# Kernel tuning notes

Hardware: AMD Instinct MI355X
Metric: run time of the kernel (lower is better)

The kernel has to match this reference:

```python
import jax
import jax.numpy as jnp
from jax import lax

D_MODEL = 2048
BATCH = 2
SEQ = 8192
DEPTH = 2

GRID_W = 64
CTX_LEN = 256
HEAD_DIM = 128
ROPE_BASE = 10000.0
EPS = 1e-6
Q_BLOCK = 128
NEG = -1e30

A_HEADS = 8
A_KV_HEADS = 2
B_HEADS = 8
B_Q_RANK = 512
B_KV_RANK = 512
B_NOPE = 128
B_ROPE = 64
B_V = 128
C_HEADS = 8
C_KV_HEADS = 2
C_WINDOW = 128
D_HEADS = 8
NA_KH = 8
NA_KW = 16

A_IN = (A_HEADS + 2 * A_KV_HEADS) * HEAD_DIM
B_IN = B_Q_RANK + B_KV_RANK + B_ROPE
AB_IN = A_IN + B_IN
AB_MIX = A_HEADS * HEAD_DIM + B_HEADS * B_V
C_IN = (C_HEADS + 2 * C_KV_HEADS) * HEAD_DIM
D_IN = 3 * D_HEADS * HEAD_DIM
CD_IN = C_IN + D_IN
CD_MIX = (C_HEADS + D_HEADS) * HEAD_DIM
D_FF = -(-8 * D_MODEL // (3 * 256)) * 256
N_AB = (DEPTH + 1) // 2
N_CD = DEPTH // 2


def rmsnorm(x, g):
    xf = x.astype(jnp.float32)
    xf = xf * lax.rsqrt(jnp.mean(xf * xf, axis=-1, keepdims=True) + EPS)
    return (xf * g.astype(jnp.float32)).astype(x.dtype)


def modulate(n, shift, scale):
    return n * (1 + scale) + shift


def swiglu(u, wg, wu, wd):
    return (jax.nn.silu(u @ wg) * (u @ wu)) @ wd


def rope_2d(n_tok, dim, dtype):
    t = jnp.arange(n_tok, dtype=jnp.int32)
    row = (t // GRID_W).astype(jnp.float32)
    col = (t % GRID_W).astype(jnp.float32)
    half = dim // 2
    inv_freq = ROPE_BASE ** (-jnp.arange(0, half, 2, dtype=jnp.float32) / half)
    ar = row[:, None] * inv_freq[None, :]
    ac = col[:, None] * inv_freq[None, :]
    ang = jnp.concatenate([ar, ar, ac, ac], axis=-1)
    return jnp.cos(ang).astype(dtype), jnp.sin(ang).astype(dtype)


def apply_rope(x, cos, sin):
    x1, x2, x3, x4 = jnp.split(x, 4, axis=-1)
    rot = jnp.concatenate([-x2, x1, -x4, x3], axis=-1)
    return x * cos[:, None, :] + rot * sin[:, None, :]


def softmax_attend(q, k, v, scale):
    s = jnp.einsum('bqgrd,bkgd->bgrqk', q, k, preferred_element_type=jnp.float32) * scale
    p = jax.nn.softmax(s, axis=-1).astype(v.dtype)
    return jnp.einsum('bgrqk,bkgd->bqgrd', p, v)


def dense_blocked(q, k, v, scale):
    B, L = q.shape[:2]
    nb = L // Q_BLOCK
    qb = jnp.moveaxis(q.reshape((B, nb, Q_BLOCK) + q.shape[2:]), 1, 0)
    ob = lax.map(lambda qi: softmax_attend(qi, k, v, scale), qb)
    return jnp.moveaxis(ob, 0, 1).reshape((B, L) + ob.shape[3:])


def qkv_heads(p, n_q, n_kv, qn, kn):
    B, L = p.shape[:2]
    q, k, v = jnp.split(p, [n_q * HEAD_DIM, (n_q + n_kv) * HEAD_DIM], axis=-1)
    q = rmsnorm(q.reshape(B, L, n_q, HEAD_DIM), qn)
    k = rmsnorm(k.reshape(B, L, n_kv, HEAD_DIM), kn)
    return q, k, v.reshape(B, L, n_kv, HEAD_DIM)


def mixer_a(p_lat, p_ctx, qn, kn, cos, sin, need_ctx):
    B, L = p_lat.shape[:2]
    n_ctx = p_ctx.shape[1]
    R = A_HEADS // A_KV_HEADS
    scale = HEAD_DIM ** -0.5
    qc, kc, vc = qkv_heads(p_ctx, A_HEADS, A_KV_HEADS, qn, kn)
    ql, kl, vl = qkv_heads(p_lat, A_HEADS, A_KV_HEADS, qn, kn)
    ql = apply_rope(ql, cos, sin)
    kl = apply_rope(kl, cos, sin)
    k_all = jnp.concatenate([kc, kl], axis=1)
    v_all = jnp.concatenate([vc, vl], axis=1)
    o_lat = dense_blocked(ql.reshape(B, L, A_KV_HEADS, R, HEAD_DIM), k_all, v_all, scale).reshape(B, L, A_HEADS * HEAD_DIM)
    o_ctx = None
    if need_ctx:
        o_ctx = softmax_attend(qc.reshape(B, n_ctx, A_KV_HEADS, R, HEAD_DIM), kc, vc, scale).reshape(B, n_ctx, A_HEADS * HEAD_DIM)
    return o_lat, o_ctx


def mla_heads(p, qa_n, kva_n, w_uq, w_ukv, rope):
    B, L = p.shape[:2]
    cq, ckv, kr = jnp.split(p, [B_Q_RANK, B_Q_RANK + B_KV_RANK], axis=-1)
    q = (rmsnorm(cq, qa_n) @ w_uq).reshape(B, L, B_HEADS, B_NOPE + B_ROPE)
    kv = (rmsnorm(ckv, kva_n) @ w_ukv).reshape(B, L, B_HEADS, B_NOPE + B_V)
    q_nope, q_rope = jnp.split(q, [B_NOPE], axis=-1)
    k_nope, v = jnp.split(kv, [B_NOPE], axis=-1)
    kr = kr[:, :, None, :]
    if rope is not None:
        q_rope = apply_rope(q_rope, rope[0], rope[1])
        kr = apply_rope(kr, rope[0], rope[1])
    q = jnp.concatenate([q_nope, q_rope], axis=-1)[:, :, :, None, :]
    k = jnp.concatenate([k_nope, jnp.broadcast_to(kr, (B, L, B_HEADS, B_ROPE))], axis=-1)
    return q, k, v


def mixer_b(p_lat, p_ctx, qa_n, kva_n, w_uq, w_ukv, cos, sin, need_ctx):
    B, L = p_lat.shape[:2]
    n_ctx = p_ctx.shape[1]
    scale = (B_NOPE + B_ROPE) ** -0.5
    qc, kc, vc = mla_heads(p_ctx, qa_n, kva_n, w_uq, w_ukv, None)
    ql, kl, vl = mla_heads(p_lat, qa_n, kva_n, w_uq, w_ukv, (cos, sin))
    k_all = jnp.concatenate([kc, kl], axis=1)
    v_all = jnp.concatenate([vc, vl], axis=1)
    o_lat = dense_blocked(ql, k_all, v_all, scale).reshape(B, L, B_HEADS * B_V)
    o_ctx = None
    if need_ctx:
        o_ctx = softmax_attend(qc, kc, vc, scale).reshape(B, n_ctx, B_HEADS * B_V)
    return o_lat, o_ctx


def mixer_c(p_lat, p_ctx, qn, kn, sink, cos, sin, need_ctx):
    B, L = p_lat.shape[:2]
    n_ctx = p_ctx.shape[1]
    G, R = C_KV_HEADS, C_HEADS // C_KV_HEADS
    nb = L // Q_BLOCK
    scale = HEAD_DIM ** -0.5
    sink_gr = sink.reshape(G, R).astype(jnp.float32)
    qc, kc, vc = qkv_heads(p_ctx, C_HEADS, C_KV_HEADS, qn, kn)
    ql, kl, vl = qkv_heads(p_lat, C_HEADS, C_KV_HEADS, qn, kn)
    ql = apply_rope(ql, cos, sin)
    kl = apply_rope(kl, cos, sin)
    qb = ql.reshape(B, nb, Q_BLOCK, G, R, HEAD_DIM)

    def band(t):
        tp = jnp.pad(t, ((0, 0), (Q_BLOCK, Q_BLOCK), (0, 0), (0, 0)))
        tb = tp.reshape(B, nb + 2, Q_BLOCK, G, HEAD_DIM)
        return jnp.concatenate([tb[:, :-2], tb[:, 1:-1], tb[:, 2:]], axis=2)

    kb, vb = band(kl), band(vl)
    n_idx = jnp.arange(nb)[:, None, None]
    qpos = n_idx * Q_BLOCK + jnp.arange(Q_BLOCK)[None, :, None]
    kpos = (n_idx - 1) * Q_BLOCK + jnp.arange(3 * Q_BLOCK)[None, None, :]
    valid = (jnp.abs(kpos - qpos) <= C_WINDOW) & (kpos >= 0) & (kpos < L)
    s_win = jnp.einsum('bnqgrd,bnkgd->bngrqk', qb, kb, preferred_element_type=jnp.float32) * scale
    s_win = jnp.where(valid[None, :, None, None], s_win, NEG)
    s_ctx = jnp.einsum('bnqgrd,bkgd->bngrqk', qb, kc, preferred_element_type=jnp.float32) * scale
    s_sink = jnp.broadcast_to(sink_gr[None, None, :, :, None, None], s_ctx.shape[:-1] + (1,))
    p = jax.nn.softmax(jnp.concatenate([s_ctx, s_win, s_sink], axis=-1), axis=-1).astype(vb.dtype)
    o = (jnp.einsum('bngrqk,bkgd->bnqgrd', p[..., :n_ctx], vc)
         + jnp.einsum('bngrqk,bnkgd->bnqgrd', p[..., n_ctx:n_ctx + 3 * Q_BLOCK], vb))
    o_lat = o.reshape(B, L, C_HEADS * HEAD_DIM)
    o_ctx = None
    if need_ctx:
        qcg = qc.reshape(B, n_ctx, G, R, HEAD_DIM)
        s = jnp.einsum('bqgrd,bkgd->bgrqk', qcg, kc, preferred_element_type=jnp.float32) * scale
        s_sink_c = jnp.broadcast_to(sink_gr[None, :, :, None, None], s.shape[:-1] + (1,))
        pc = jax.nn.softmax(jnp.concatenate([s, s_sink_c], axis=-1), axis=-1)[..., :n_ctx].astype(vc.dtype)
        o_ctx = jnp.einsum('bgrqk,bkgd->bqgrd', pc, vc).reshape(B, n_ctx, C_HEADS * HEAD_DIM)
    return o_lat, o_ctx


def mixer_d(p_lat, p_ctx, qn, kn, rpb, need_ctx):
    B, L = p_lat.shape[:2]
    n_ctx = p_ctx.shape[1]
    rows = L // GRID_W
    kh = min(NA_KH, rows)
    scale = HEAD_DIM ** -0.5
    qc, kc, vc = qkv_heads(p_ctx, D_HEADS, D_HEADS, qn, kn)
    ql, kl, vl = qkv_heads(p_lat, D_HEADS, D_HEADS, qn, kn)
    grid = (B, rows, GRID_W, D_HEADS, HEAD_DIM)
    qg, kg, vg = ql.reshape(grid), kl.reshape(grid), vl.reshape(grid)
    cols = jnp.arange(GRID_W)
    col_start = jnp.clip(cols - NA_KW // 2, 0, GRID_W - NA_KW)
    col_idx = col_start[:, None] + jnp.arange(NA_KW)[None, :]
    bias_cols = rpb[:, :, col_idx - cols[:, None] + NA_KW - 1].astype(jnp.float32)

    def row_block(args):
        qr, r = args
        rs = jnp.clip(r - kh // 2, 0, rows - kh)
        kq = lax.dynamic_slice_in_dim(kg, rs, kh, axis=1)[:, :, col_idx]
        vq = lax.dynamic_slice_in_dim(vg, rs, kh, axis=1)[:, :, col_idx]
        s_nb = jnp.einsum('bchd,bicjhd->bhcij', qr, kq, preferred_element_type=jnp.float32) * scale
        di = rs + jnp.arange(kh) - r
        s_nb = s_nb + jnp.transpose(bias_cols[:, di + NA_KH - 1], (0, 2, 1, 3))[None]
        s_ctx = jnp.einsum('bchd,bkhd->bhck', qr, kc, preferred_element_type=jnp.float32) * scale
        s = jnp.concatenate([s_ctx, s_nb.reshape(B, D_HEADS, GRID_W, kh * NA_KW)], axis=-1)
        p = jax.nn.softmax(s, axis=-1).astype(vq.dtype)
        p_nb = p[..., n_ctx:].reshape(B, D_HEADS, GRID_W, kh, NA_KW)
        return (jnp.einsum('bhck,bkhd->bchd', p[..., :n_ctx], vc)
                + jnp.einsum('bhcij,bicjhd->bchd', p_nb, vq))

    o = lax.map(row_block, (jnp.moveaxis(qg, 1, 0), jnp.arange(rows)))
    o_lat = jnp.moveaxis(o, 0, 1).reshape(B, L, D_HEADS * HEAD_DIM)
    o_ctx = None
    if need_ctx:
        o_ctx = softmax_attend(qc[:, :, :, None, :], kc, vc, scale).reshape(B, n_ctx, D_HEADS * HEAD_DIM)
    return o_lat, o_ctx


def setup_inputs(seed: int = 0) -> dict:
    key = jax.random.key(seed)
    ks = iter(jax.random.split(key, 32))
    f32 = jnp.float32

    def nrm(shape, s=1.0):
        return jax.random.normal(next(ks), shape, f32) * s

    def gain(shape):
        return 1.0 + nrm(shape, 0.02)

    D = D_MODEL
    return {
        'x': nrm((BATCH, SEQ, D)),
        'c': nrm((BATCH, D)),
        'ctx': nrm((BATCH, CTX_LEN, D)),
        'c_ctx': nrm((D,)),
        'w_mod': nrm((DEPTH, D, 6 * D), D ** -0.5),
        'b_mod': nrm((DEPTH, 6 * D), 0.02),
        'g_mix_pre': gain((DEPTH, D)),
        'g_mix_post': gain((DEPTH, D)),
        'g_ffn_pre': gain((DEPTH, D)),
# ... rest of the reference not shown
```

## Files before the change

### kernel.hip

```cpp
#include <hip/hip_runtime.h>
#include <hip/hip_cooperative_groups.h>
#include <cstdio>
#include <cstdint>
namespace cg = cooperative_groups;
__device__ __forceinline__ int fresh_tid(int wave0) { int l; asm volatile("v_mbcnt_lo_u32_b32 %0, -1, 0\n\tv_mbcnt_hi_u32_b32 %0, -1, %0" : "=v"(l)); return wave0 * 64 + l; }
namespace pg8 {
#define PG8_LAS __attribute__((address_space(3)))
typedef unsigned short bf16_t;
typedef short bf16x8 __attribute__((ext_vector_type(8)));
typedef float f32x4 __attribute__((ext_vector_type(4)));
typedef unsigned u32x4 __attribute__((ext_vector_type(4)));
constexpr int BM = 256, BK = 64, HALF = 128, HTB = HALF * BK * 2  , STAGE_BYTES = 8 * HTB, NXCD = 8, WGM = 8;

__host__ __device__ __forceinline__ int lds_byte(int r, int c) { const int st = (r >> 4) * 2 + (c >> 5), rr = r & 15, cc = c & 31, ob = rr * 64 + cc * 2; return st * 1024 + (ob ^ (((ob >> 9) & 1) << 5)); }
__host__ __device__ __forceinline__ void stage_rc(int b, int& R, int& C) { const int st = b / 1024, sb = b % 1024, swz = sb ^ (((sb >> 9) & 1) << 5); R = (st >> 1) * 16 + swz / 64; C = (st & 1) * 32 + (swz % 64) / 2; }
__host__ __device__ __forceinline__ int perm32(int rho) { const int n = rho >> 4, i = rho & 15; return 8 * (i >> 2) + 4 * n + (i & 3); }

struct Unit { int pm, pn; };
struct Gemm { const bf16_t* A; const bf16_t* Bt; int M, N, K, lda, ldb, nNr; };
__host__ __device__ __forceinline__ Gemm mk_gemm(const bf16_t* A, const bf16_t* Bt, int M, int N, int K, int lda) { Gemm g; g.A = A; g.Bt = Bt; g.M = M; g.N = N; g.K = K; g.lda = lda; g.ldb = K; g.nNr = N / BM; return g; }

struct StaticOrder {
    int nM, nN, nwg, G, c;
    __host__ __device__ void init(int M, int N, int G_, int c_) { nM = M / BM; nN = N / BM; nwg = nM * nN; G = G_; c = c_; }
// ... 190 lines not shown
#undef PG8_LDB
#undef PG8_MMA
#undef PG8_WAIT_V
#undef PG8_WAIT_L
#undef PG8_BAR
#undef PG8_SCHED
}
}
namespace att {
typedef unsigned short bf16;
typedef short bf16x8 __attribute__((ext_vector_type(8)));
typedef short s16x4 __attribute__((ext_vector_type(4)));
typedef float f32x16 __attribute__((ext_vector_type(16)));
typedef unsigned u32x4 __attribute__((ext_vector_type(4)));
constexpr int NW = 8, QBLK = 32, KVBLK = 64;
constexpr int SHM_V = KVBLK * 128 * 2;
#define SBAR() __builtin_amdgcn_sched_barrier(0)
__device__ __forceinline__ int crow(int r, int hi) { return (r & 3) + 8 * (r >> 2) + 4 * hi; }
__device__ __forceinline__ unsigned cvtpk(float lo, float hi) { unsigned r; asm volatile("v_cvt_pk_bf16_f32 %0, %1, %2" : "=v"(r) : "v"(lo), "v"(hi)); return r; }

struct Args {
  const bf16* Q; const bf16* K; const bf16* K2; const bf16* V; bf16* O;
  int ldq, ldk, ldk2, ldv, ldo;
  int NT, nctx, ctx_row0, lat_row0;
  float C, thr_raw;
  int qpos0, kpos0;
  float sink_l2;
  int r0, klo;
  const float* rpb; float inv_scale;
  const float* qgain;
  int qrope_t0;
};

__device__ __forceinline__ void partialSM(f32x16& p0, f32x16& p1, float& m_reg, float& mn, float& alpha, const float C, const float thr_raw) {
  float pmax = p0[0];
#pragma unroll
  for (int r = 1; r < 16; ++r) pmax = fmaxf(pmax, p0[r]);
#pragma unroll
  for (int r = 0; r < 16; ++r) pmax = fmaxf(pmax, p1[r]);
  { auto rr = __builtin_amdgcn_permlane32_swap(__float_as_uint(pmax), __float_as_uint(pmax), false, false);
    pmax = fmaxf(__uint_as_float(rr[0]), __uint_as_float(rr[1])); }
  if (__builtin_expect(__all(pmax - m_reg <= thr_raw), 1)) { mn = m_reg; alpha = 1.f; }
  else { mn = fmaxf(m_reg, pmax); alpha = __builtin_amdgcn_exp2f((m_reg - mn) * C); m_reg = mn; }
  const float mnC = -mn * C;
#pragma unroll
  for (int r = 0; r < 16; ++r) p0[r] = fmaf(p0[r], C, mnC);
#pragma unroll
  for (int r = 0; r < 16; ++r) p1[r] = fmaf(p1[r], C, mnC);
#pragma unroll
  for (int r = 0; r < 16; ++r) p0[r] = __builtin_amdgcn_exp2f(p0[r]);
}
__device__ __forceinline__ void finishSM(f32x16& p0, f32x16& p1, float alpha, float& l_reg, bf16x8& pa0, bf16x8& pa1, bf16x8& pa2, bf16x8& pa3) {
#pragma unroll
  for (int r = 0; r < 16; ++r) p1[r] = __builtin_amdgcn_exp2f(p1[r]);
  float ps = 0;
#pragma unroll
  for (int r = 0; r < 16; ++r) ps += p0[r];
#pragma unroll
  for (int r = 0; r < 16; ++r) ps += p1[r];
  { auto rr = __builtin_amdgcn_permlane32_swap(__float_as_uint(ps), __float_as_uint(ps), false, false);
    ps = __uint_as_float(rr[0]) + __uint_as_float(rr[1]); }
  l_reg = l_reg * alpha + ps;
#define PK4(P, BASE, OUT) do { unsigned a0 = cvtpk(P[BASE + 0], P[BASE + 1]), a1 = cvtpk(P[BASE + 2], P[BASE + 3]);   \
    unsigned b0 = cvtpk(P[BASE + 4], P[BASE + 5]), b1 = cvtpk(P[BASE + 6], P[BASE + 7]);                              \
    auto r0 = __builtin_amdgcn_permlane32_swap(a0, b0, false, false); auto r1 = __builtin_amdgcn_permlane32_swap(a1, b1, false, false); \
    u32x4 w = {r0[0], r1[0], r0[1], r1[1]}; OUT = *reinterpret_cast<bf16x8*>(&w); } while (0)
  PK4(p0, 0, pa0); PK4(p0, 8, pa1); PK4(p1, 0, pa2); PK4(p1, 8, pa3);
#undef PK4
}
template <int DQ> __device__ __forceinline__ int kswz(int row, int colB) { return row * (DQ * 2) + (colB ^ ((row & 7) << 4)); }
typedef const __attribute__((address_space(3))) bf16x8* lds_b128_ptr;
template <int DQ> __device__ __forceinline__ void qkt(f32x16& p0, f32x16& p1, const int (&kx)[4], int koff, const bf16x8* qr) {
  p0 = f32x16{}; p1 = f32x16{};
  lds_b128_ptr k0 = (lds_b128_ptr)(unsigned)(kx[0] + koff), k1 = (lds_b128_ptr)(unsigned)(kx[1] + koff), k2 = (lds_b128_ptr)(unsigned)(kx[2] + koff), k3 = (lds_b128_ptr)(unsigned)(kx[3] + koff);
#pragma unroll
  for (int d0 = 0; d0 < DQ / 16; ++d0) { lds_b128_ptr kp = (d0 & 3) == 0 ? k0 : (d0 & 3) == 1 ? k1 : (d0 & 3) == 2 ? k2 : k3;
    const bf16x8 b0 = kp[(d0 >> 2) * 8];
    const bf16x8 b1 = kp[(d0 >> 2) * 8 + 32 * DQ * 2 / 16];
    p0 = __builtin_amdgcn_mfma_f32_32x32x16_bf16(b0, qr[d0], p0, 0, 0, 0);
    p1 = __builtin_amdgcn_mfma_f32_32x32x16_bf16(b1, qr[d0], p1, 0, 0, 0); }
}
__device__ __forceinline__ int v_st(int k, int c) { const int kk = (k & ~0xC) | ((k & 4) << 1) | ((k & 8) >> 1); return ((kk >> 3) * 4 + (c >> 5)) * 512 + ((kk & 7) * 32 + (c & 31)) * 2; }
__device__ __forceinline__ int v_rd_base(int lane) { return ((lane & 3) << 3) | (((lane >> 2) & 3) << 6) | (((lane >> 4) & 1) << 5) | (((lane >> 5) & 1) << 8); }
constexpr int v_rd_off(int d0, int ks, int half) { return d0 * 512 + ks * 4096 + half * 2048; }
template <int OFF> __device__ __forceinline__ s16x4 tr_read(int vb) {
  s16x4 r; asm volatile("ds_read_b64_tr_b16 %0, %1 offset:%2" : "=&v"(r) : "v"(vb), "i"(OFF) : "memory"); return r;
}
template <int D0> __device__ __forceinline__ void pv_one(f32x16& od, int vb, bf16x8 pa0, bf16x8 pa1, bf16x8 pa2, bf16x8 pa3) {
  const s16x4 l0 = tr_read<v_rd_off(D0, 0, 0)>(vb), h0 = tr_read<v_rd_off(D0, 0, 1)>(vb), l1 = tr_read<v_rd_off(D0, 1, 0)>(vb), h1 = tr_read<v_rd_off(D0, 1, 1)>(vb);
  const s16x4 l2 = tr_read<v_rd_off(D0, 2, 0)>(vb), h2 = tr_read<v_rd_off(D0, 2, 1)>(vb), l3 = tr_read<v_rd_off(D0, 3, 0)>(vb), h3 = tr_read<v_rd_off(D0, 3, 1)>(vb);
  asm volatile("s_waitcnt lgkmcnt(0)" ::: "memory"); SBAR();
#define PK(L, H) (bf16x8){L[0], L[1], L[2], L[3], H[0], H[1], H[2], H[3]}
  od = __builtin_amdgcn_mfma_f32_32x32x16_bf16(pa0, PK(l0, h0), od, 0, 0, 0);
  od = __builtin_amdgcn_mfma_f32_32x32x16_bf16(pa1, PK(l1, h1), od, 0, 0, 0);
  od = __builtin_amdgcn_mfma_f32_32x32x16_bf16(pa2, PK(l2, h2), od, 0, 0, 0);
  od = __builtin_amdgcn_mfma_f32_32x32x16_bf16(pa3, PK(l3, h3), od, 0, 0, 0);
#undef PK
}
__device__ __forceinline__ void pv_d0(f32x16* o, int vb, bf16x8 pa0, bf16x8 pa1, bf16x8 pa2, bf16x8 pa3) {
  pv_one<0>(o[0], vb, pa0, pa1, pa2, pa3); pv_one<1>(o[1], vb, pa0, pa1, pa2, pa3); pv_one<2>(o[2], vb, pa0, pa1, pa2, pa3); pv_one<3>(o[3], vb, pa0, pa1, pa2, pa3);
}
template <int MODE> __device__ __forceinline__ void maskf(f32x16& p0, f32x16& p1, int t, const Args& a, int wid, int r32, int hi, const float* bias_lds) {
  if constexpr (MODE == 0) { return; }
  else {
    if (t < a.nctx) return;
    if constexpr (MODE == 1) {
      const int kb = a.kpos0 + (t - a.nctx) * 64, qw = a.qpos0 + wid * 32;
      if (kb + 63 - qw <= 128 && qw + 31 - kb <= 128) return;
      const int q = qw + r32;
#pragma unroll
      for (int r = 0; r < 16; ++r) { const int d0 = kb + crow(r, hi) - q, d1 = d0 + 32;
        if (d0 > 128 || d0 < -128) p0[r] = -1e30f;
        if (d1 > 128 || d1 < -128) p1[r] = -1e30f; }
    } else {
      const int kr = a.klo + (t - a.nctx), rq = a.r0 + (wid >> 1);
      const int rs = min(max(rq - 4, 0), 120);
      if (kr < rs || kr >= rs + 8) {
#pragma unroll
        for (int r = 0; r < 16; ++r) { p0[r] = -1e30f; p1[r] = -1e30f; }
        return; }
      const int c = (wid & 1) * 32 + r32, cs = min(max(c - 8, 0), 48);
      int cb = 4 * hi - c + 63, vb = 4 * hi - cs;
      asm volatile("" : "+v"(cb), "+v"(vb));
      const float* bp = bias_lds + (kr - rq + 7) * 128 + cb;
#pragma unroll
      for (int r = 0; r < 16; ++r) { const int k0 = (r & 3) + 8 * (r >> 2), k1 = k0 + 32;
        const float b0 = bp[k0], b1 = bp[k1];
        p0[r] = ((unsigned)(k0 + vb) < 16u) ? fmaf(b0, a.inv_scale, p0[r]) : -1e30f;
        p1[r] = ((unsigned)(k1 + vb) < 16u) ? fmaf(b1, a.inv_scale, p1[r]) : -1e30f;
        if ((r & 3) == 3) SBAR(); }
    }
  }
}

template <int DQ, int MODE>
__device__ __forceinline__ void attn_unit(const Args& a, char* lds, const int wave0) {
  constexpr int SHM_K = KVBLK * DQ * 2, NQ = DQ / 16, OFF_K = 3 * SHM_V, OFF_WS = OFF_K + 2 * SHM_K;
  const int tid = fresh_tid(wave0), wid = tid >> 6, lane = tid & 63, r32 = lane & 31, hi = lane >> 5;
  char* V_lds = lds; char* K_lds = lds + OFF_K;
  float* ws = (float*)(lds + OFF_WS) + wid * 64; float* li_l = ws; float* al_l = ws + 32;
  float* bias_l = (float*)(lds + OFF_WS + 2048);
  if constexpr (MODE == 2) { if (tid < 465) bias_l[(tid / 31) * 128 + 48 + (tid % 31)] = a.rpb[tid]; }
  float m_reg = -1e30f, l_reg = 0; f32x16 o[4] = {}; bf16x8 qr[NQ];
  const float C = a.C, thr_raw = a.thr_raw;
  const bf16* Qw = a.Q + (long)(wid * QBLK + r32) * a.ldq + hi * 8;
#pragma unroll
  for (int d0 = 0; d0 < NQ; ++d0) qr[d0] = *reinterpret_cast<const bf16x8*>(Qw + d0 * 16);
  if constexpr (DQ == 128) {
    if (a.qgain) { float xf[8][8]; float ss = 0.f;
#pragma unroll
      for (int d0 = 0; d0 < 8; ++d0)
#pragma unroll
        for (int e = 0; e < 8; ++e) { xf[d0][e] = __uint_as_float(((unsigned)(unsigned short)qr[d0][e]) << 16); ss += xf[d0][e] * xf[d0][e]; }
      { auto rr = __builtin_amdgcn_permlane32_swap(__float_as_uint(ss), __float_as_uint(ss), false, false); ss = __uint_as_float(rr[0]) + __uint_as_float(rr[1]); }
      const float rstd = rsqrtf(ss * (1.0f / 128.0f) + 1e-6f);
#pragma unroll
      for (int d0 = 0; d0 < 8; ++d0) { const float* gp = a.qgain + d0 * 16 + hi * 8;
#pragma unroll
        for (int e = 0; e < 8; ++e) xf[d0][e] = xf[d0][e] * rstd * gp[e]; }
      if (a.qrope_t0 >= 0) { const int t = a.qrope_t0 + wid * QBLK + r32; const float prow = (float)(t >> 6), pcol = (float)(t & 63);
#pragma unroll
        for (int half = 0; half < 2; ++half)
#pragma unroll
          for (int blk = 0; blk < 2; ++blk)
#pragma unroll
            for (int e = 0; e < 8; ++e) { const int j = blk * 16 + hi * 8 + e, da = 4 * half + blk, db = da + 2;
              const float inv_freq = __builtin_amdgcn_exp2f(-(float)j * (13.287712379549449f / 32.0f)); float rev = (half ? pcol : prow) * inv_freq * 0.15915494309189535f; rev -= rintf(rev);
              const float sn = __builtin_amdgcn_sinf(rev), cs = __builtin_amdgcn_cosf(rev);
              const float x = xf[da][e], y = xf[db][e]; xf[da][e] = x * cs - y * sn; xf[db][e] = y * cs + x * sn; } }
#pragma unroll
      for (int d0 = 0; d0 < 8; ++d0) { bf16x8 w;
#pragma unroll
        for (int e = 0; e < 8; ++e) { unsigned u = __float_as_uint(xf[d0][e]); u = (u + 0x7fffu + ((u >> 16) & 1u)) >> 16; w[e] = (short)u; }
        qr[d0] = w; } } }
  if constexpr (DQ == 192) {
    if (a.qrope_t0 >= 0) { const int t = a.qrope_t0 + wid * QBLK + r32; const float prow = (float)(t >> 6), pcol = (float)(t & 63);
#pragma unroll
      for (int half = 0; half < 2; ++half) { bf16x8 xa = qr[8 + 2 * half], xb = qr[9 + 2 * half]; const float pos = half ? pcol : prow;
#pragma unroll
        for (int e = 0; e < 8; ++e) { const int j = hi * 8 + e;
          const float inv_freq = __builtin_amdgcn_exp2f(-(float)j * (13.287712379549449f / 16.0f)); float rev = pos * inv_freq * 0.15915494309189535f; rev -= rintf(rev);
          const float sn = __builtin_amdgcn_sinf(rev), cs = __builtin_amdgcn_cosf(rev);
          const float x = __uint_as_float(((unsigned)(unsigned short)xa[e]) << 16), y = __uint_as_float(((unsigned)(unsigned short)xb[e]) << 16);
          const float nx = x * cs - y * sn, ny = y * cs + x * sn; unsigned ux = __float_as_uint(nx), uy = __float_as_uint(ny);
          ux = (ux + 0x7fffu + ((ux >> 16) & 1u)) >> 16; uy = (uy + 0x7fffu + ((uy >> 16) & 1u)) >> 16; xa[e] = (short)ux; xb[e] = (short)uy; }
        qr[8 + 2 * half] = xa; qr[9 + 2 * half] = xb; } } }
  const int vb0 = (int)(uintptr_t)V_lds + v_rd_base(lane);
  int kx[4];
#pragma unroll
  for (int q = 0; q < 4; ++q) kx[q] = (int)(uintptr_t)K_lds + r32 * (DQ * 2) + ((q * 32 + hi * 16) ^ ((r32 & 7) << 4));
  constexpr int KP = DQ / 64;
  int koff[KP]; bool kk2[KP]; int voff[2];
#pragma unroll
  for (int i = 0; i < KP; ++i) { const int q = (wid * KP + i) * 64 + lane, row = q / (DQ / 8), cs = q % (DQ / 8), c = cs ^ (row & 7);
    kk2[i] = (DQ == 192) && c >= 16; koff[i] = kk2[i] ? row * a.ldk2 + (c - 16) * 8 : row * a.ldk + c * 8; }
#pragma unroll
  for (int i = 0; i < 2; ++i) { const int q = (wid * 2 + i) * 64 + lane, sub = q >> 5, within = q & 31, kk = (sub >> 2) * 8 + (within >> 2), c = (sub & 3) * 32 + (within & 3) * 8;
    const int k = (kk & ~0xC) | ((kk & 4) << 1) | ((kk & 8) >> 1); voff[i] = k * a.ldv + c; }
  const unsigned kdst0 = (unsigned)(uintptr_t)K_lds + (unsigned)(wid * KP) * 1024u, vdst0 = (unsigned)(uintptr_t)V_lds + (unsigned)(wid * 2) * 1024u;
#define KROW(t) ((t) < a.nctx ? a.ctx_row0 + 64 * (t) : a.lat_row0 + 64 * ((t) - a.nctx))
#define GLDS16(gsrc, ldst) do { unsigned keep_; asm volatile("s_mov_b32 %0, m0\n\ts_mov_b32 m0, %2\n\ts_nop 0\n\tglobal_load_lds_dwordx4 %1, off\n\ts_mov_b32 m0, %0" : "=&s"(keep_) : "v"(gsrc), "s"(ldst) : "memory"); } while (0)
#define DMA(t) do { const long kr_ = KROW(t); const unsigned kd_ = (unsigned)__builtin_amdgcn_readfirstlane((int)(kdst0 + (unsigned)(((t) & 1) * SHM_K))), vd_ = (unsigned)__builtin_amdgcn_readfirstlane((int)(vdst0 + (unsigned)(((t) % 3) * SHM_V))); \
    const bf16* vp_ = a.V + kr_ * a.ldv; const bf16* kp_ = a.K + kr_ * a.ldk; const bf16* kp2_ = (DQ == 192) ? a.K2 + kr_ * a.ldk2 : kp_; \
    _Pragma("unroll") for (int i_ = 0; i_ < KP; ++i_) { const bf16* g_ = ((DQ == 192) && kk2[i_] ? kp2_ : kp_) + koff[i_]; GLDS16(g_, kd_ + (unsigned)i_ * 1024u); } \
    _Pragma("unroll") for (int i_ = 0; i_ < 2; ++i_) GLDS16(vp_ + voff[i_], vd_ + (unsigned)i_ * 1024u); } while (0)
#define WAIT_BAR() asm volatile("s_waitcnt vmcnt(0) lgkmcnt(0)\n\ts_barrier" ::: "memory")
#define RESC(al) do { if (__any((al) < 1.f)) { if (hi == 0) al_l[r32] = (al); asm volatile("s_waitcnt lgkmcnt(0)" ::: "memory"); \
    _Pragma("unroll") for (int d = 0; d < 4; ++d) _Pragma("unroll") for (int r = 0; r < 16; ++r) o[d][r] *= al_l[crow(r, hi)]; } } while (0)
  f32x16 pA0, pA1, pB0, pB1; float mnA, mnB, alA, alB; bf16x8 pa0, pa1, pa2, pa3; const int NT = a.NT;
#define STEP(j, PN0, PN1, MNN, ALN, PP0, PP1, ALP) do { const int j_ = (j); \
    WAIT_BAR();                            \
    if (j_ + 1 < NT) DMA(j_ + 1);          \
    SBAR(); qkt<DQ>(PN0, PN1, kx, (j_ & 1) * SHM_K, qr); maskf<MODE>(PN0, PN1, j_, a, wid, r32, hi, bias_l); \
    finishSM(PP0, PP1, ALP, l_reg, pa0, pa1, pa2, pa3); SBAR(); \
    pv_d0(o, vb0 + ((j_ - 1) % 3) * SHM_V, pa0, pa1, pa2, pa3); partialSM(PN0, PN1, m_reg, MNN, ALN, C, thr_raw); \
    RESC(ALN); } while (0)
  DMA(0); DMA(1);
  WAIT_BAR();
  qkt<DQ>(pA0, pA1, kx, 0, qr); maskf<MODE>(pA0, pA1, 0, a, wid, r32, hi, bias_l); partialSM(pA0, pA1, m_reg, mnA, alA, C, thr_raw);
  for (int j = 1; j + 1 < NT; j += 2) {
    STEP(j, pB0, pB1, mnB, alB, pA0, pA1, alA);
    STEP(j + 1, pA0, pA1, mnA, alA, pB0, pB1, alB);
  }
  STEP(NT - 1, pB0, pB1, mnB, alB, pA0, pA1, alA);
  finishSM(pB0, pB1, alB, l_reg, pa0, pa1, pa2, pa3); SBAR();
  pv_d0(o, vb0 + ((NT - 1) % 3) * SHM_V, pa0, pa1, pa2, pa3);
  if constexpr (MODE == 1) l_reg += __builtin_amdgcn_exp2f(a.sink_l2 - m_reg * C);
  if (hi == 0) li_l[r32] = l_reg; asm volatile("s_waitcnt lgkmcnt(0)" ::: "memory");
  float rli[16];
#pragma unroll
  for (int r = 0; r < 16; ++r) rli[r] = __builtin_amdgcn_rcpf(li_l[crow(r, hi)]);
  asm volatile("s_waitcnt lgkmcnt(0)\n\ts_barrier" ::: "memory");
  { bf16* stg = (bf16*)(lds + wid * 8704);
#pragma unroll
    for (int r = 0; r < 16; ++r) { const int orow = crow(r, hi);
#pragma unroll
      for (int d0 = 0; d0 < 4; ++d0) { const float v = o[d0][r] * rli[r]; unsigned u = __float_as_uint(v); u = (u + 0x7fffu + ((u >> 16) & 1u)) >> 16; stg[orow * 136 + d0 * 32 + r32] = (bf16)u; } }
    asm volatile("s_waitcnt lgkmcnt(0)" ::: "memory");
    bf16* Ow = a.O + (long)(wid * QBLK) * a.ldo;
#pragma unroll
    for (int i = 0; i < 8; ++i) { const int row = i * 4 + (lane >> 4), ch = lane & 15; const u32x4 v = *(const u32x4*)(stg + row * 136 + ch * 8); *(u32x4*)(Ow + (long)row * a.ldo + ch * 8) = v; } }
  asm volatile("s_waitcnt lgkmcnt(0)\n\ts_barrier" ::: "memory");
#undef KROW
#undef GLDS16
#undef DMA
#undef WAIT_BAR
#undef RESC
#undef STEP
}
#undef SBAR
}
#define LAS __attribute__((address_space(3)))
typedef unsigned short bf16;
typedef float f32x4 __attribute__((ext_vector_type(4)));
typedef unsigned v4u __attribute__((ext_vector_type(4)));
typedef unsigned v2u __attribute__((ext_vector_type(2)));
constexpr int NWAVES = 8, NTHR = 512;
constexpr int DM = 2048, SEQ = 8192, NCTX = 256, MLAT = 2 * SEQ, MALL = MLAT + 2 * NCTX, DFF = 5632;
constexpr int N_IN0 = 2816, N_IN1 = 4608, N_UQ = 1536, N_UKV = 2048, N_GU = 2 * DFF;
constexpr float EPS = 1e-6f;
// ... 60 lines not shown
__device__ __forceinline__ void xcd_barrier(const XcdBarrier& b) {
    asm volatile("s_waitcnt vmcnt(0)" ::: "memory");
    __syncthreads();
    if (threadIdx.x == 0) {
        unsigned* bar = b.bar;
        __builtin_amdgcn_s_waitcnt(0);
        unsigned nloc = b.st[0], nx = b.st[1];
        if (nloc == 0u) { xcd_barrier_complete(bar, b.x, nloc, nx); b.st[0] = nloc; b.st[1] = nx; }
        const unsigned old = xb_add(&bar[XB_XSUB(b.x)], 1u);
        const unsigned gen = old / nloc;
        if (old + 1u == (gen + 1u) * nloc) {
            __builtin_amdgcn_fence(__ATOMIC_RELEASE, "agent");
            asm volatile("s_waitcnt vmcnt(0)" ::: "memory");
            const unsigned og = xb_add(&bar[XB_TOP], 1u);
            const unsigned tg = og / nx;
            if (og + 1u == (tg + 1u) * nx) xb_add(&bar[XB_TOPGEN], 1u);
            else XB_SPIN(xb_ld(&bar[XB_TOPGEN]) == tg, bar);
            __builtin_amdgcn_fence(__ATOMIC_ACQUIRE, "agent");
            xb_add(&bar[XB_XGEN(b.x)], 1u);
            asm volatile("s_waitcnt vmcnt(0)" ::: "memory");
        } else {
            XB_SPIN(xb_ld(&bar[XB_XGEN(b.x)]) == gen, bar);
            __builtin_amdgcn_fence(__ATOMIC_ACQUIRE, "agent");
            asm volatile("s_waitcnt vmcnt(0)" ::: "memory");
        }
    }
    __syncthreads();
}

struct KArgs { const float* in[29]; float* out; unsigned char* ws; };
typedef const __attribute__((address_space(4))) KArgs* KAP;
__device__ __forceinline__ KAP kargs() { KAP p = (KAP)__builtin_amdgcn_kernarg_segment_ptr(); asm volatile("" : "+s"(p)); return p; }

__device__ __forceinline__ void transpose_item(const float* W, int K, int N, bf16* WT, int k0, int n0, int drow0, LAS float* scr, int lane) {
#pragma unroll 8
    for (int i = 0; i < 32; ++i) { const int kk = 2 * i + (lane >> 5); scr[kk * 33 + (lane & 31)] = __builtin_nontemporal_load(W + (size_t)(k0 + kk) * N + n0 + (lane & 31)); }
    asm volatile("s_waitcnt lgkmcnt(0)" ::: "memory");
    const int c = lane & 7;
#pragma unroll
    for (int j = 0; j < 4; ++j) { const int n = (lane >> 3) + 8 * j; const LAS float* s = scr + (8 * c) * 33 + n;
        v4u o; o.x = pk2(s[0 * 33], s[1 * 33]); o.y = pk2(s[2 * 33], s[3 * 33]); o.z = pk2(s[4 * 33], s[5 * 33]); o.w = pk2(s[6 * 33], s[7 * 33]);
        *(v4u*)(WT + (size_t)(drow0 + n) * K + k0 + 8 * c) = o; }
    asm volatile("s_waitcnt lgkmcnt(0)" ::: "memory");
}
__device__ __forceinline__ bool conv_matrix(int& it, const float* W, int K, int N, bf16* WT, int mode, LAS float* scr, int lane) {
    const int nblk = N / 32, items = (K / 64) * nblk;
    if (it >= items) { it -= items; return false; }
    const int kb = it / nblk, nb = it % nblk, n0 = 32 * nb;
    const int drow0 = mode == 0 ? n0 : ((n0 >> 7) * 256 + (mode == 2 ? 128 : 0) + (n0 & 127));
    transpose_item(W, K, N, WT, 64 * kb, n0, drow0, scr, lane);
    return true;
}
__device__ __forceinline__ void p0_weights(KAP a, LAS unsigned char* lds, int gw, int NGW, int wave, int lane) {
    LAS float* scr = (LAS float*)(lds + wave * 8704);
    unsigned char* ws = a->ws;
    constexpr int I_TOTAL = (2048 / 64) * (2624 / 32) + (512 / 64) * (1536 / 32) + (512 / 64) * (2048 / 32) + 2 * (2048 / 64) * (2048 / 32) + (2048 / 64) * (4608 / 32)
                          + 4 * (2048 / 64) * (DFF / 32) + 2 * (DFF / 64) * (2048 / 32);
    for (int item = gw; item < I_TOTAL; item += NGW) {
        int it = item;
        if (conv_matrix(it, a->in[13], 2048, 2624, (bf16*)(ws + WS_WIN0), 0, scr, lane)) continue;
        if (conv_matrix(it, a->in[19], 512, 1536, (bf16*)(ws + WS_WUQ), 0, scr, lane)) continue;
        if (conv_matrix(it, a->in[20], 512, 2048, (bf16*)(ws + WS_WUKV), 0, scr, lane)) continue;
        if (conv_matrix(it, a->in[14], 2048, 2048, (bf16*)(ws + WS_WOUT0), 0, scr, lane)) continue;
        if (conv_matrix(it, a->in[21], 2048, 4608, (bf16*)(ws + WS_WIN1), 0, scr, lane)) continue;
        if (conv_matrix(it, a->in[22], 2048, 2048, (bf16*)(ws + WS_WOUT1), 0, scr, lane)) continue;
        if (conv_matrix(it, a->in[10], 2048, DFF, (bf16*)(ws + WS_WGU), 1, scr, lane)) continue;
        if (conv_matrix(it, a->in[10] + (size_t)2048 * DFF, 2048, DFF, (bf16*)(ws + WS_WGU + 44 * MiB), 1, scr, lane)) continue;
        if (conv_matrix(it, a->in[11], 2048, DFF, (bf16*)(ws + WS_WGU), 2, scr, lane)) continue;
        if (conv_matrix(it, a->in[11] + (size_t)2048 * DFF, 2048, DFF, (bf16*)(ws + WS_WGU + 44 * MiB), 2, scr, lane)) continue;
        if (conv_matrix(it, a->in[12], DFF, 2048, (bf16*)(ws + WS_WD), 0, scr, lane)) continue;
        conv_matrix(it, a->in[12] + (size_t)2048 * DFF, DFF, 2048, (bf16*)(ws + WS_WD + 22 * MiB), 0, scr, lane);
    }
}
__device__ __forceinline__ void p0_mod(KAP a, LAS unsigned char* lds, int tid) {
    LAS float* sv = (LAS float*)lds;
    LAS float* red = (LAS float*)(lds + 24576);
    const int blk = blockIdx.x; if (blk >= 256) return;
    const int layer = blk >> 7, col0 = (blk & 127) * 96;
    for (int i = tid; i < 3 * 2048; i += NTHR) { const int v = i >> 11, k = i & 2047; const float x = v < 2 ? a->in[1][v * 2048 + k] : a->in[3][k]; sv[i] = silu_f(x); }
    __syncthreads();
    const int c4 = tid % 24, ks = tid / 24;
    if (ks < 21) {
        const float* W = a->in[4] + (size_t)layer * 2048 * 12288 + col0 + 4 * c4;
        f32x4 a0 = {0, 0, 0, 0}, a1 = a0, a2 = a0;
#pragma unroll 8
        for (int k = ks; k < 2048; k += 21) { const f32x4 w = __builtin_nontemporal_load((const f32x4*)(W + (size_t)k * 12288)); a0 += w * sv[k]; a1 += w * sv[2048 + k]; a2 += w * sv[4096 + k]; }
        LAS float* r = red + ks * 288 + 4 * c4;
        *(LAS f32x4*)(r) = a0; *(LAS f32x4*)(r + 96) = a1; *(LAS f32x4*)(r + 192) = a2;
    }
    __syncthreads();
    if (tid < 288) { float s = 0.f;
        for (int q = 0; q < 21; ++q) s += red[q * 288 + tid];
        const int v = tid / 96, j = tid % 96;
        ((float*)(a->ws + WS_MOD))[(size_t)(layer * 3 + v) * 12288 + col0 + j] = s + a->in[5][layer * 12288 + col0 + j]; }
// ... 103 lines not shown
        float cs = 1.f, sn = 0.f; if (lat) rope_cs((lane >> 5) ? pc : pr, lane & 31, 1.0f / 32.0f, cs, sn);
        heads_finish<2>(row + 1024, ia, xk, yk, akn, lat, cs, sn, lane);
        norm512_finish(row + 1536, c1, bqn, lane); norm512_finish(row + 2048, c2, bkvn, lane);
    }
}
__device__ __forceinline__ void prep_qb(bf16* QB, int gw, int NGW, int lane) {
    for (int m = gw; m < MLAT; m += NGW) {
        bf16* row = QB + (size_t)m * N_UQ; const int t = m & (SEQ - 1); const float pr = (float)(t >> 6), pc = (float)(t & 63);
#pragma unroll
        for (int i = 0; i < 4; ++i) rope64(row + (2 * i + (lane >> 5)) * 192 + 128, pr, pc, lane & 31);
    }
}
__device__ __forceinline__ void prep_cd(bf16* P, const float* cqn, const float* ckn, const float* dqn, const float* dkn, int gw, int NGW, int lane) {
    const int ia = 64 * (lane >> 5) + (lane & 31);
    for (int m = gw; m < MALL; m += NGW) {
        bf16* row = P + (size_t)m * N_IN1; const bool lat = m < MLAT; const int t = m & (SEQ - 1); const float pr = (float)(t >> 6), pc = (float)(t & 63);
        float cs = 1.f, sn = 0.f; if (lat) rope_cs((lane >> 5) ? pc : pr, lane & 31, 1.0f / 32.0f, cs, sn);
        float xk[2], yk[2], xd[8], yd[8];
        heads_load<2>(row + 1024, ia, xk, yk); heads_load<8>(row + 2560, ia, xd, yd);
        heads_finish<2>(row + 1024, ia, xk, yk, ckn, lat, cs, sn, lane); heads_finish<8>(row + 2560, ia, xd, yd, dkn, false, 1.f, 0.f, lane);
    }
}
constexpr float LOG2E = 1.4426950408889634f;
__device__ __forceinline__ void attn_phase_ab(const bf16* P0, const bf16* QB, const bf16* KVB, bf16* OB, const float* aqn, char* lds, const int wave0) {
    const int c = blockIdx.x, G = gridDim.x;
    for (int id = c; id < 1024 + 32; id += G) {
        att::Args a{};
        int mixer, b, h, qrow0, NT;
        if (id < 1024) { const int rnd = id >> 8, cc = id & 255; mixer = rnd >> 1; b = rnd & 1; h = cc & 7; qrow0 = b * SEQ + (cc >> 3) * 256; NT = 132; }
        else { const int cc = id - 1024; mixer = cc >> 4; b = (cc >> 3) & 1; h = cc & 7; qrow0 = MLAT + b * NCTX; NT = 4; }
        a.NT = NT; a.nctx = 4; a.ctx_row0 = MLAT + b * NCTX; a.lat_row0 = b * SEQ; a.ldo = DM; a.qrope_t0 = (id < 1024) ? (qrow0 - b * SEQ) : -1;
        if (mixer == 0) {
            a.Q = P0 + (size_t)qrow0 * N_IN0 + h * 128; a.ldq = N_IN0; a.K = P0 + 1024 + (h >> 2) * 128; a.ldk = N_IN0; a.K2 = nullptr; a.ldk2 = 0; a.V = P0 + 1280 + (h >> 2) * 128; a.ldv = N_IN0;
            a.O = OB + (size_t)qrow0 * DM + h * 128; const float scale = 0.08838834764831845f; a.C = scale * LOG2E; a.thr_raw = 8.0f / scale; a.qgain = aqn;

#ifndef DIS_A
            att::attn_unit<128, 0>(a, lds, wave0);
#endif

        } else {
            a.Q = QB + (size_t)qrow0 * N_UQ + h * 192; a.ldq = N_UQ; a.K = KVB + h * 256; a.ldk = N_UKV; a.K2 = P0 + 2560; a.ldk2 = N_IN0; a.V = KVB + h * 256 + 128; a.ldv = N_UKV;
            a.O = OB + (size_t)qrow0 * DM + 1024 + h * 128; const float scale = 0.07216878364870322f; a.C = scale * LOG2E; a.thr_raw = 8.0f / scale;

#ifndef DIS_B
            att::attn_unit<192, 0>(a, lds, wave0);
#endif

        }
    }
}
__device__ __forceinline__ void attn_phase_cd(const bf16* P1, bf16* OB, const float* sink, const float* rpb, const float* cqn, const float* dqn, char* lds, const int wave0) {
    const int c = blockIdx.x, G = gridDim.x;
    for (int id = c; id < 1024; id += G) {
        att::Args a{};
        const int rnd = id >> 8, cc = id & 255, mixer = rnd >> 1, b = rnd & 1, h = cc & 7, qb = cc >> 3, qrow0 = b * SEQ + qb * 256;
        a.nctx = 4; a.ctx_row0 = MLAT + b * NCTX; a.ldo = DM; a.ldq = a.ldk = a.ldv = N_IN1; a.K2 = nullptr; a.ldk2 = 0;
        const float scale = 0.08838834764831845f; a.C = scale * LOG2E; a.thr_raw = 8.0f / scale; a.inv_scale = 1.0f / scale;
        if (mixer == 0) {
            const int kbase = min(max(qb * 256 - 128, 0), SEQ - 512);
            a.NT = 12; a.lat_row0 = b * SEQ + kbase; a.qpos0 = qb * 256; a.kpos0 = kbase; a.sink_l2 = __uint_as_float((unsigned)__builtin_amdgcn_readfirstlane((int)__float_as_uint(sink[h]))) * LOG2E;
            a.qgain = cqn; a.qrope_t0 = qb * 256; a.Q = P1 + (size_t)qrow0 * N_IN1 + h * 128; a.K = P1 + 1024 + (h >> 2) * 128; a.V = P1 + 1280 + (h >> 2) * 128; a.O = OB + (size_t)qrow0 * DM + h * 128;

#ifndef DIS_C
            att::attn_unit<128, 1>(a, lds, wave0);
#endif

        } else {
            const int r0 = qb * 4, klo = min(max(r0 - 4, 0), 116);
            a.NT = 16; a.lat_row0 = b * SEQ + klo * 64; a.r0 = r0; a.klo = klo; a.rpb = rpb + h * (15 * 31);
            a.qgain = dqn; a.qrope_t0 = -1; a.Q = P1 + (size_t)qrow0 * N_IN1 + 1536 + h * 128; a.K = P1 + 2560 + h * 128; a.V = P1 + 3584 + h * 128; a.O = OB + (size_t)qrow0 * DM + 1024 + h * 128;

#ifndef DIS_D
            att::attn_unit<128, 2>(a, lds, wave0);
#endif

        }
    }
}

__global__ void __launch_bounds__(NTHR, 2) fwd_megakernel(KArgs args) {
    extern __shared__ __attribute__((aligned(16))) unsigned char lds[];
    cg::grid_group grid = cg::this_grid();
    LAS unsigned char* ldsl = (LAS unsigned char*)lds;
    const int wave0 = __builtin_amdgcn_readfirstlane(threadIdx.x >> 6);
    const int G = gridDim.x, NGW = G * NWAVES;
#define PHASE_IDS() const int tid = fresh_tid(wave0); const int lane = tid & 63, wave = __builtin_amdgcn_readfirstlane(tid >> 6), gw = blockIdx.x * NWAVES + wave; (void)wave; (void)gw; (void)lane
#define WSB (kargs()->ws)
#define x_ (kargs()->in[0])
#define ctx_ (kargs()->in[2])
#define out_ (kargs()->out)
// ... 109 lines not shown
```

Measured before the change: 4.749 ms.

## Fold softmax scale into Q and subtract running max via MFMA accumulator

Folds the softmax scale and log2e into the query (into the RMSNorm gain for normed heads and into the MLA up-projection weights at conversion time), so the scores come out already in the log2 domain. The running max is stored as a negated 16-wide accumulator that seeds the first QK^T MFMA, so the max subtraction costs no separate FMA pass. The sliding-window mask is also rewritten with unsigned range compares. This removes per-element scaling work from the softmax inner loop, but it relies on every query path (including B's rope part and the bias/rpb scaling in mode 2) being rescaled consistently, and rounding the pre-scaled weights to bf16 may shift numerics slightly.

```diff
diff --git a/kernel.hip b/kernel.hip
--- a/kernel.hip
+++ b/kernel.hip
@@ -246,7 +246,7 @@
   int qrope_t0;
 };
 
-__device__ __forceinline__ void partialSM(f32x16& p0, f32x16& p1, float& m_reg, float& mn, float& alpha, const float C, const float thr_raw) {
+template <bool FIRST> __device__ __forceinline__ void partialSM(f32x16& p0, f32x16& p1, float& m_reg, float& alpha, f32x16& negm, const float thr) {
   float pmax = p0[0];
 #pragma unroll
   for (int r = 1; r < 16; ++r) pmax = fmaxf(pmax, p0[r]);
@@ -254,13 +254,17 @@
   for (int r = 0; r < 16; ++r) pmax = fmaxf(pmax, p1[r]);
   { auto rr = __builtin_amdgcn_permlane32_swap(__float_as_uint(pmax), __float_as_uint(pmax), false, false);
     pmax = fmaxf(__uint_as_float(rr[0]), __uint_as_float(rr[1])); }
-  if (__builtin_expect(__all(pmax - m_reg <= thr_raw), 1)) { mn = m_reg; alpha = 1.f; }
-  else { mn = fmaxf(m_reg, pmax); alpha = __builtin_amdgcn_exp2f((m_reg - mn) * C); m_reg = mn; }
-  const float mnC = -mn * C;
-#pragma unroll
-  for (int r = 0; r < 16; ++r) p0[r] = fmaf(p0[r], C, mnC);
-#pragma unroll
-  for (int r = 0; r < 16; ++r) p1[r] = fmaf(p1[r], C, mnC);
+  alpha = 1.f;
+  if (FIRST || !__builtin_expect(__all(pmax <= thr), 1)) {
+    const float delta = FIRST ? pmax : fmaxf(pmax, 0.f);
+    m_reg += delta; if (!FIRST) alpha = __builtin_amdgcn_exp2f(-delta);
+#pragma unroll
+    for (int r = 0; r < 16; ++r) { p0[r] -= delta; p1[r] -= delta; }
+    const float nm = -m_reg;
+#pragma unroll
+    for (int r = 0; r < 16; ++r) negm[r] = nm;
+    asm volatile("" : "+v"(negm));
+  }
 #pragma unroll
   for (int r = 0; r < 16; ++r) p0[r] = __builtin_amdgcn_exp2f(p0[r]);
 }
@@ -284,15 +288,14 @@
 }
 template <int DQ> __device__ __forceinline__ int kswz(int row, int colB) { return row * (DQ * 2) + (colB ^ ((row & 7) << 4)); }
 typedef const __attribute__((address_space(3))) bf16x8* lds_b128_ptr;
-template <int DQ> __device__ __forceinline__ void qkt(f32x16& p0, f32x16& p1, const int (&kx)[4], int koff, const bf16x8* qr) {
-  p0 = f32x16{}; p1 = f32x16{};
+template <int DQ> __device__ __forceinline__ void qkt(f32x16& p0, f32x16& p1, const int (&kx)[4], int koff, const bf16x8* qr, const f32x16& negm) {
   lds_b128_ptr k0 = (lds_b128_ptr)(unsigned)(kx[0] + koff), k1 = (lds_b128_ptr)(unsigned)(kx[1] + koff), k2 = (lds_b128_ptr)(unsigned)(kx[2] + koff), k3 = (lds_b128_ptr)(unsigned)(kx[3] + koff);
 #pragma unroll
   for (int d0 = 0; d0 < DQ / 16; ++d0) { lds_b128_ptr kp = (d0 & 3) == 0 ? k0 : (d0 & 3) == 1 ? k1 : (d0 & 3) == 2 ? k2 : k3;
     const bf16x8 b0 = kp[(d0 >> 2) * 8];
     const bf16x8 b1 = kp[(d0 >> 2) * 8 + 32 * DQ * 2 / 16];
-    p0 = __builtin_amdgcn_mfma_f32_32x32x16_bf16(b0, qr[d0], p0, 0, 0, 0);
-    p1 = __builtin_amdgcn_mfma_f32_32x32x16_bf16(b1, qr[d0], p1, 0, 0, 0); }
+    if (d0 == 0) { p0 = __builtin_amdgcn_mfma_f32_32x32x16_bf16(b0, qr[0], negm, 0, 0, 0); p1 = __builtin_amdgcn_mfma_f32_32x32x16_bf16(b1, qr[0], negm, 0, 0, 0); }
+    else { p0 = __builtin_amdgcn_mfma_f32_32x32x16_bf16(b0, qr[d0], p0, 0, 0, 0); p1 = __builtin_amdgcn_mfma_f32_32x32x16_bf16(b1, qr[d0], p1, 0, 0, 0); } }
 }
 __device__ __forceinline__ int v_st(int k, int c) { const int kk = (k & ~0xC) | ((k & 4) << 1) | ((k & 8) >> 1); return ((kk >> 3) * 4 + (c >> 5)) * 512 + ((kk & 7) * 32 + (c & 31)) * 2; }
 __device__ __forceinline__ int v_rd_base(int lane) { return ((lane & 3) << 3) | (((lane >> 2) & 3) << 6) | (((lane >> 4) & 1) << 5) | (((lane >> 5) & 1) << 8); }
@@ -321,11 +324,12 @@
     if constexpr (MODE == 1) {
       const int kb = a.kpos0 + (t - a.nctx) * 64, qw = a.qpos0 + wid * 32;
       if (kb + 63 - qw <= 128 && qw + 31 - kb <= 128) return;
-      const int q = qw + r32;
-#pragma unroll
-      for (int r = 0; r < 16; ++r) { const int d0 = kb + crow(r, hi) - q, d1 = d0 + 32;
-        if (d0 > 128 || d0 < -128) p0[r] = -1e30f;
-        if (d1 > 128 || d1 < -128) p1[r] = -1e30f; }
+      int base = kb + 4 * hi - (qw + r32);
+      asm volatile("" : "+v"(base));
+#pragma unroll
+      for (int r = 0; r < 16; ++r) { const int d0 = base + (r & 3) + 8 * (r >> 2);
+        if ((unsigned)(d0 + 128) > 256u) p0[r] = -1e30f;
+        if ((unsigned)(d0 + 160) > 256u) p1[r] = -1e30f; }
     } else {
       const int kr = a.klo + (t - a.nctx), rq = a.r0 + (wid >> 1);
       const int rs = min(max(rq - 4, 0), 120);
@@ -355,8 +359,8 @@
   float* ws = (float*)(lds + OFF_WS) + wid * 64; float* li_l = ws; float* al_l = ws + 32;
   float* bias_l = (float*)(lds + OFF_WS + 2048);
   if constexpr (MODE == 2) { if (tid < 465) bias_l[(tid / 31) * 128 + 48 + (tid % 31)] = a.rpb[tid]; }
-  float m_reg = -1e30f, l_reg = 0; f32x16 o[4] = {}; bf16x8 qr[NQ];
-  const float C = a.C, thr_raw = a.thr_raw;
+  float m_reg = 0.f, l_reg = 0; f32x16 o[4] = {}; bf16x8 qr[NQ];
+  const float thr = a.thr_raw;
   const bf16* Qw = a.Q + (long)(wid * QBLK + r32) * a.ldq + hi * 8;
 #pragma unroll
   for (int d0 = 0; d0 < NQ; ++d0) qr[d0] = *reinterpret_cast<const bf16x8*>(Qw + d0 * 16);
@@ -367,7 +371,7 @@
 #pragma unroll
         for (int e = 0; e < 8; ++e) { xf[d0][e] = __uint_as_float(((unsigned)(unsigned short)qr[d0][e]) << 16); ss += xf[d0][e] * xf[d0][e]; }
       { auto rr = __builtin_amdgcn_permlane32_swap(__float_as_uint(ss), __float_as_uint(ss), false, false); ss = __uint_as_float(rr[0]) + __uint_as_float(rr[1]); }
-      const float rstd = rsqrtf(ss * (1.0f / 128.0f) + 1e-6f);
+      const float rstd = rsqrtf(ss * (1.0f / 128.0f) + 1e-6f) * a.C;
 #pragma unroll
       for (int d0 = 0; d0 < 8; ++d0) { const float* gp = a.qgain + d0 * 16 + hi * 8;
 #pragma unroll
@@ -425,13 +429,14 @@
 #define STEP(j, PN0, PN1, MNN, ALN, PP0, PP1, ALP) do { const int j_ = (j); \
     WAIT_BAR();                            \
     if (j_ + 1 < NT) DMA(j_ + 1);          \
-    SBAR(); qkt<DQ>(PN0, PN1, kx, (j_ & 1) * SHM_K, qr); maskf<MODE>(PN0, PN1, j_, a, wid, r32, hi, bias_l); \
+    SBAR(); qkt<DQ>(PN0, PN1, kx, (j_ & 1) * SHM_K, qr, negm); maskf<MODE>(PN0, PN1, j_, a, wid, r32, hi, bias_l); \
     finishSM(PP0, PP1, ALP, l_reg, pa0, pa1, pa2, pa3); SBAR(); \
-    pv_d0(o, vb0 + ((j_ - 1) % 3) * SHM_V, pa0, pa1, pa2, pa3); partialSM(PN0, PN1, m_reg, MNN, ALN, C, thr_raw); \
+    pv_d0(o, vb0 + ((j_ - 1) % 3) * SHM_V, pa0, pa1, pa2, pa3); partialSM<false>(PN0, PN1, m_reg, ALN, negm, thr); \
     RESC(ALN); } while (0)
   DMA(0); DMA(1);
+  f32x16 negm = f32x16{}; asm volatile("" : "+v"(negm));
   WAIT_BAR();
-  qkt<DQ>(pA0, pA1, kx, 0, qr); maskf<MODE>(pA0, pA1, 0, a, wid, r32, hi, bias_l); partialSM(pA0, pA1, m_reg, mnA, alA, C, thr_raw);
+  qkt<DQ>(pA0, pA1, kx, 0, qr, negm); maskf<MODE>(pA0, pA1, 0, a, wid, r32, hi, bias_l); partialSM<true>(pA0, pA1, m_reg, alA, negm, thr);
   for (int j = 1; j + 1 < NT; j += 2) {
     STEP(j, pB0, pB1, mnB, alB, pA0, pA1, alA);
     STEP(j + 1, pA0, pA1, mnA, alA, pB0, pB1, alB);
@@ -439,7 +444,7 @@
   STEP(NT - 1, pB0, pB1, mnB, alB, pA0, pA1, alA);
   finishSM(pB0, pB1, alB, l_reg, pa0, pa1, pa2, pa3); SBAR();
   pv_d0(o, vb0 + ((NT - 1) % 3) * SHM_V, pa0, pa1, pa2, pa3);
-  if constexpr (MODE == 1) l_reg += __builtin_amdgcn_exp2f(a.sink_l2 - m_reg * C);
+  if constexpr (MODE == 1) l_reg += __builtin_amdgcn_exp2f(a.sink_l2 - m_reg);
   if (hi == 0) li_l[r32] = l_reg; asm volatile("s_waitcnt lgkmcnt(0)" ::: "memory");
   float rli[16];
 #pragma unroll
@@ -566,9 +571,9 @@
 typedef const __attribute__((address_space(4))) KArgs* KAP;
 __device__ __forceinline__ KAP kargs() { KAP p = (KAP)__builtin_amdgcn_kernarg_segment_ptr(); asm volatile("" : "+s"(p)); return p; }
 
-__device__ __forceinline__ void transpose_item(const float* W, int K, int N, bf16* WT, int k0, int n0, int drow0, LAS float* scr, int lane) {
+__device__ __forceinline__ void transpose_item(const float* W, int K, int N, bf16* WT, int k0, int n0, int drow0, LAS float* scr, int lane, const float wsc) {
 #pragma unroll 8
-    for (int i = 0; i < 32; ++i) { const int kk = 2 * i + (lane >> 5); scr[kk * 33 + (lane & 31)] = __builtin_nontemporal_load(W + (size_t)(k0 + kk) * N + n0 + (lane & 31)); }
+    for (int i = 0; i < 32; ++i) { const int kk = 2 * i + (lane >> 5); scr[kk * 33 + (lane & 31)] = __builtin_nontemporal_load(W + (size_t)(k0 + kk) * N + n0 + (lane & 31)) * wsc; }
     asm volatile("s_waitcnt lgkmcnt(0)" ::: "memory");
     const int c = lane & 7;
 #pragma unroll
@@ -577,12 +582,12 @@
         *(v4u*)(WT + (size_t)(drow0 + n) * K + k0 + 8 * c) = o; }
     asm volatile("s_waitcnt lgkmcnt(0)" ::: "memory");
 }
-__device__ __forceinline__ bool conv_matrix(int& it, const float* W, int K, int N, bf16* WT, int mode, LAS float* scr, int lane) {
+__device__ __forceinline__ bool conv_matrix(int& it, const float* W, int K, int N, bf16* WT, int mode, LAS float* scr, int lane, const float wsc = 1.0f) {
     const int nblk = N / 32, items = (K / 64) * nblk;
     if (it >= items) { it -= items; return false; }
     const int kb = it / nblk, nb = it % nblk, n0 = 32 * nb;
     const int drow0 = mode == 0 ? n0 : ((n0 >> 7) * 256 + (mode == 2 ? 128 : 0) + (n0 & 127));
-    transpose_item(W, K, N, WT, 64 * kb, n0, drow0, scr, lane);
+    transpose_item(W, K, N, WT, 64 * kb, n0, drow0, scr, lane, wsc);
     return true;
 }
 __device__ __forceinline__ void p0_weights(KAP a, LAS unsigned char* lds, int gw, int NGW, int wave, int lane) {
@@ -593,7 +598,7 @@
     for (int item = gw; item < I_TOTAL; item += NGW) {
         int it = item;
         if (conv_matrix(it, a->in[13], 2048, 2624, (bf16*)(ws + WS_WIN0), 0, scr, lane)) continue;
-        if (conv_matrix(it, a->in[19], 512, 1536, (bf16*)(ws + WS_WUQ), 0, scr, lane)) continue;
+        if (conv_matrix(it, a->in[19], 512, 1536, (bf16*)(ws + WS_WUQ), 0, scr, lane, 0.07216878364870322f * 1.4426950408889634f)) continue;
         if (conv_matrix(it, a->in[20], 512, 2048, (bf16*)(ws + WS_WUKV), 0, scr, lane)) continue;
         if (conv_matrix(it, a->in[14], 2048, 2048, (bf16*)(ws + WS_WOUT0), 0, scr, lane)) continue;
         if (conv_matrix(it, a->in[21], 2048, 4608, (bf16*)(ws + WS_WIN1), 0, scr, lane)) continue;
@@ -763,7 +768,7 @@
         a.NT = NT; a.nctx = 4; a.ctx_row0 = MLAT + b * NCTX; a.lat_row0 = b * SEQ; a.ldo = DM; a.qrope_t0 = (id < 1024) ? (qrow0 - b * SEQ) : -1;
         if (mixer == 0) {
             a.Q = P0 + (size_t)qrow0 * N_IN0 + h * 128; a.ldq = N_IN0; a.K = P0 + 1024 + (h >> 2) * 128; a.ldk = N_IN0; a.K2 = nullptr; a.ldk2 = 0; a.V = P0 + 1280 + (h >> 2) * 128; a.ldv = N_IN0;
-            a.O = OB + (size_t)qrow0 * DM + h * 128; const float scale = 0.08838834764831845f; a.C = scale * LOG2E; a.thr_raw = 8.0f / scale; a.qgain = aqn;
+            a.O = OB + (size_t)qrow0 * DM + h * 128; const float scale = 0.08838834764831845f; a.C = scale * LOG2E; a.thr_raw = 8.0f * LOG2E; a.qgain = aqn;
 
 #ifndef DIS_A
             att::attn_unit<128, 0>(a, lds, wave0);
@@ -771,7 +776,7 @@
 
         } else {
             a.Q = QB + (size_t)qrow0 * N_UQ + h * 192; a.ldq = N_UQ; a.K = KVB + h * 256; a.ldk = N_UKV; a.K2 = P0 + 2560; a.ldk2 = N_IN0; a.V = KVB + h * 256 + 128; a.ldv = N_UKV;
-            a.O = OB + (size_t)qrow0 * DM + 1024 + h * 128; const float scale = 0.07216878364870322f; a.C = scale * LOG2E; a.thr_raw = 8.0f / scale;
+            a.O = OB + (size_t)qrow0 * DM + 1024 + h * 128; const float scale = 0.07216878364870322f; a.C = scale * LOG2E; a.thr_raw = 8.0f * LOG2E;
 
 #ifndef DIS_B
             att::attn_unit<192, 0>(a, lds, wave0);
@@ -786,7 +791,7 @@
         att::Args a{};
         const int rnd = id >> 8, cc = id & 255, mixer = rnd >> 1, b = rnd & 1, h = cc & 7, qb = cc >> 3, qrow0 = b * SEQ + qb * 256;
         a.nctx = 4; a.ctx_row0 = MLAT + b * NCTX; a.ldo = DM; a.ldq = a.ldk = a.ldv = N_IN1; a.K2 = nullptr; a.ldk2 = 0;
-        const float scale = 0.08838834764831845f; a.C = scale * LOG2E; a.thr_raw = 8.0f / scale; a.inv_scale = 1.0f / scale;
+        const float scale = 0.08838834764831845f; a.C = scale * LOG2E; a.thr_raw = 8.0f * LOG2E; a.inv_scale = LOG2E;
         if (mixer == 0) {
             const int kbase = min(max(qb * 256 - 128, 0), SEQ - 512);
             a.NT = 12; a.lat_row0 = b * SEQ + kbase; a.qpos0 = qb * 256; a.kpos0 = kbase; a.sink_l2 = __uint_as_float((unsigned)__builtin_amdgcn_readfirstlane((int)__float_as_uint(sink[h]))) * LOG2E;
```

New measurement: 4.660 ms. No clear change (-1.9%).
